# Optimization experiments

Hardware: AMD Instinct MI355X
Metric: run time of the kernel (lower is better)

Reference implementation:

```python
import jax
import jax.numpy as jnp
from jax import lax

D_MODEL = 2048
BATCH = 1
SEQ = 16384
DEPTH = 2

MLA_HEADS = D_MODEL // 256
MLA_NOPE_DIM = 128
MLA_ROPE_DIM = 64
MLA_V_DIM = 128
Q_LORA = D_MODEL // 4
KV_LORA = D_MODEL // 8
SWA_HEADS = D_MODEL // 256
SWA_KV_HEADS = SWA_HEADS // 4
SWA_HEAD_DIM = 128
WINDOW = 128
Q_BLOCK = 128
ROPE_THETA = 10000.0
MLA_OUT = MLA_HEADS * MLA_V_DIM
SWA_OUT = SWA_HEADS * SWA_HEAD_DIM
D_MIX = MLA_OUT + SWA_OUT
C_Q_END = Q_LORA
C_KV_END = C_Q_END + KV_LORA
K_PE_END = C_KV_END + MLA_ROPE_DIM
Q_S_END = K_PE_END + SWA_HEADS * SWA_HEAD_DIM
K_S_END = Q_S_END + SWA_KV_HEADS * SWA_HEAD_DIM
IN_COLS = K_S_END + SWA_KV_HEADS * SWA_HEAD_DIM
D_FF_DENSE = 5632
N_EXPERTS = 8
TOP_K = 2
D_FF_EXPERT = 7168
MOE_BLOCK = 512
N_DENSE = (DEPTH + 1) // 2
N_MOE = DEPTH // 2
ALPHA = (2 * DEPTH) ** 0.25
BETA = (8 * DEPTH) ** -0.25
LN_EPS = 1e-5
RMS_EPS = 1e-6
NEG_INF = -1e30


def layer_norm(x, g, b):
    xf = x.astype(jnp.float32)
    mu = jnp.mean(xf, axis=-1, keepdims=True)
    var = jnp.mean(jnp.square(xf - mu), axis=-1, keepdims=True)
    y = (xf - mu) * lax.rsqrt(var + LN_EPS) * g.astype(jnp.float32) + b.astype(jnp.float32)
    return y.astype(x.dtype)


def rms_norm(x, g):
    xf = x.astype(jnp.float32)
    y = xf * lax.rsqrt(jnp.mean(jnp.square(xf), axis=-1, keepdims=True) + RMS_EPS) * g.astype(jnp.float32)
    return y.astype(x.dtype)


def rope_tables(seq, dim):
    inv_freq = ROPE_THETA ** (-jnp.arange(0, dim, 2, dtype=jnp.float32) / dim)
    ang = jnp.arange(seq, dtype=jnp.float32)[:, None] * inv_freq[None, :]
    return jnp.cos(ang), jnp.sin(ang)


def apply_rope(t, cos, sin):
    tf = t.astype(jnp.float32)
    t1, t2 = jnp.split(tf, 2, axis=-1)
    c = cos[None, :, None, :]
    s = sin[None, :, None, :]
    return jnp.concatenate([t1 * c - t2 * s, t2 * c + t1 * s], axis=-1).astype(t.dtype)


def mla_attention(q_nope, q_pe, k_nope, k_pe, v):
    B, S, H, _ = q_nope.shape
    nb = S // Q_BLOCK
    scale = (MLA_NOPE_DIM + MLA_ROPE_DIM) ** -0.5
    qn = q_nope.reshape(B, nb, Q_BLOCK, H, MLA_NOPE_DIM).transpose(1, 0, 2, 3, 4)
    qp = q_pe.reshape(B, nb, Q_BLOCK, H, MLA_ROPE_DIM).transpose(1, 0, 2, 3, 4)

    def one_block(args):
        qn_b, qp_b = args
        s = (jnp.einsum('bqhd,bkhd->bhqk', qn_b, k_nope, preferred_element_type=jnp.float32)
             + jnp.einsum('bqhr,bkr->bhqk', qp_b, k_pe, preferred_element_type=jnp.float32)) * scale
        p = jax.nn.softmax(s, axis=-1).astype(v.dtype)
        return jnp.einsum('bhqk,bkhv->bqhv', p, v)

    o = lax.map(one_block, (qn, qp))
    return o.transpose(1, 0, 2, 3, 4).reshape(B, S, H, MLA_V_DIM)


def windowed_sink_gqa(q, k, v, sink):
    B, S, Hq, D = q.shape
    Hkv = k.shape[2]
    G = Hq // Hkv
    nb = S // Q_BLOCK
    qb = q.reshape(B, nb, Q_BLOCK, Hkv, G, D)
    pad = ((0, 0), (Q_BLOCK, Q_BLOCK), (0, 0), (0, 0))
    kp = jnp.pad(k, pad).reshape(B, nb + 2, Q_BLOCK, Hkv, D)
    vp = jnp.pad(v, pad).reshape(B, nb + 2, Q_BLOCK, Hkv, D)
    kb = jnp.concatenate([kp[:, :-2], kp[:, 1:-1], kp[:, 2:]], axis=2)
    vb = jnp.concatenate([vp[:, :-2], vp[:, 1:-1], vp[:, 2:]], axis=2)
    blk = jnp.arange(nb)[:, None] * Q_BLOCK
    qpos = blk + jnp.arange(Q_BLOCK)[None, :]
    kpos = blk - Q_BLOCK + jnp.arange(3 * Q_BLOCK)[None, :]
    mask = ((jnp.abs(qpos[:, :, None] - kpos[:, None, :]) <= WINDOW)
            & (kpos[:, None, :] >= 0) & (kpos[:, None, :] < S))
    s = jnp.einsum('bnqhgd,bnkhd->bnhgqk', qb, kb, preferred_element_type=jnp.float32) * (D ** -0.5)
    s = jnp.where(mask[None, :, None, None, :, :], s, NEG_INF)
    sink_f = sink.astype(jnp.float32).reshape(Hkv, G)[None, None, :, :, None, None]
    m = jnp.maximum(jnp.max(s, axis=-1, keepdims=True), sink_f)
    e = jnp.exp(s - m)
    p = (e / (jnp.sum(e, axis=-1, keepdims=True) + jnp.exp(sink_f - m))).astype(v.dtype)
    o = jnp.einsum('bnhgqk,bnkhd->bnqhgd', p, vb)
    return o.reshape(B, S, Hq, D)


def token_mixer(x, w_in, g_cq, w_qb, g_ckv, w_kvb, sink, g_out_mla, g_out_swa, w_out,
                cos_m, sin_m, cos_s, sin_s):
    B, S, _ = x.shape
    proj = x @ w_in
    c_q, c_kv, k_pe, q_s, k_s, v_s = jnp.split(
        proj, [C_Q_END, C_KV_END, K_PE_END, Q_S_END, K_S_END], axis=-1)
    q = (rms_norm(c_q, g_cq) @ w_qb).reshape(B, S, MLA_HEADS, MLA_NOPE_DIM + MLA_ROPE_DIM)
    q_nope = q[..., :MLA_NOPE_DIM]
    q_pe = apply_rope(q[..., MLA_NOPE_DIM:], cos_m, sin_m)
    kv = (rms_norm(c_kv, g_ckv) @ w_kvb).reshape(B, S, MLA_HEADS, MLA_NOPE_DIM + MLA_V_DIM)
    k_nope = kv[..., :MLA_NOPE_DIM]
    v_m = kv[..., MLA_NOPE_DIM:]
    k_pe = apply_rope(k_pe[:, :, None, :], cos_m, sin_m)[:, :, 0, :]
    o_mla = mla_attention(q_nope, q_pe, k_nope, k_pe, v_m).reshape(B, S, MLA_OUT)
    q_s = apply_rope(q_s.reshape(B, S, SWA_HEADS, SWA_HEAD_DIM), cos_s, sin_s)
    k_s = apply_rope(k_s.reshape(B, S, SWA_KV_HEADS, SWA_HEAD_DIM), cos_s, sin_s)
    v_s = v_s.reshape(B, S, SWA_KV_HEADS, SWA_HEAD_DIM)
    o_swa = windowed_sink_gqa(q_s, k_s, v_s, sink).reshape(B, S, SWA_OUT)
    merged = jnp.concatenate([rms_norm(o_mla, g_out_mla), rms_norm(o_swa, g_out_swa)], axis=-1)
    return merged @ w_out


def swiglu(x, wg, wu, wd):
    return (jax.nn.silu(x @ wg) * (x @ wu)) @ wd


def moe_swiglu(x, w_router, wg, wu, wd):
    B, S, D = x.shape
    N = B * S
    NK = N * TOP_K
    xf = x.reshape(N, D)
    logits = (xf @ w_router).astype(jnp.float32)
    top_l, top_e = lax.top_k(logits, TOP_K)
    gates = jax.nn.softmax(top_l, axis=-1).astype(x.dtype)
    flat_e = top_e.reshape(-1)
    flat_tok = jnp.repeat(jnp.arange(N, dtype=jnp.int32), TOP_K)
    flat_g = gates.reshape(-1)
    order = jnp.argsort(flat_e)
    se, stok, sg = flat_e[order], flat_tok[order], flat_g[order]
    counts = jnp.bincount(flat_e, length=N_EXPERTS)
    offs = jnp.cumsum(counts) - counts
    padded = (counts + MOE_BLOCK - 1) // MOE_BLOCK * MOE_BLOCK
    pad_end = jnp.cumsum(padded)
    pad_offs = pad_end - padded
    dest = pad_offs[se] + jnp.arange(NK, dtype=jnp.int32) - offs[se]
    cap = -(-NK // MOE_BLOCK) * MOE_BLOCK + N_EXPERTS * MOE_BLOCK
    n_blk = cap // MOE_BLOCK
    tok_buf = jnp.zeros((cap,), jnp.int32).at[dest].set(stok)
    gate_buf = jnp.zeros((cap,), x.dtype).at[dest].set(sg)
    blk_e = jnp.minimum(jnp.searchsorted(pad_end, jnp.arange(n_blk) * MOE_BLOCK, side='right'),
                        N_EXPERTS - 1).astype(jnp.int32)
    xs = xf[tok_buf].reshape(n_blk, MOE_BLOCK, D)

    def expert_block(args):
        xb, e = args
        return (jax.nn.silu(xb @ wg[e]) * (xb @ wu[e])) @ wd[e]

    ys = lax.map(expert_block, (xs, blk_e)).reshape(cap, D)
    out = jnp.zeros((N, D), x.dtype).at[tok_buf].add(ys * gate_buf[:, None])
    return out.reshape(B, S, D)


def setup_inputs(seed: int = 0) -> dict:
    key = jax.random.key(seed)
    ks = jax.random.split(key, 24)

    def nrm(k, shape, scale):
        return jax.random.normal(k, shape, jnp.float32) * scale

    def gain(k, shape):
        return 1.0 + 0.02 * jax.random.normal(k, shape, jnp.float32)

    x = jax.random.normal(ks[0], (BATCH, SEQ, D_MODEL), jnp.float32)
    v_cols = SWA_KV_HEADS * SWA_HEAD_DIM
    in_scale = jnp.concatenate([jnp.ones((IN_COLS - v_cols,), jnp.float32),
                                jnp.full((v_cols,), BETA, jnp.float32)])
    w_in = nrm(ks[1], (DEPTH, D_MODEL, IN_COLS), D_MODEL ** -0.5) * in_scale
    g_cq = gain(ks[2], (DEPTH, Q_LORA))
    w_qb = nrm(ks[3], (DEPTH, Q_LORA, MLA_HEADS * (MLA_NOPE_DIM + MLA_ROPE_DIM)), Q_LORA ** -0.5)
    g_ckv = gain(ks[4], (DEPTH, KV_LORA))
    kv_scale = jnp.tile(jnp.concatenate([jnp.ones((MLA_NOPE_DIM,), jnp.float32),
                                         jnp.full((MLA_V_DIM,), BETA, jnp.float32)]), MLA_HEADS)
    w_kvb = nrm(ks[5], (DEPTH, KV_LORA, MLA_HEADS * (MLA_NOPE_DIM + MLA_V_DIM)), KV_LORA ** -0.5) * kv_scale
    sink = nrm(ks[6], (DEPTH, SWA_HEADS), 0.5)
    g_out_mla = gain(ks[7], (DEPTH, MLA_OUT))
    g_out_swa = gain(ks[8], (DEPTH, SWA_OUT))
    w_out = nrm(ks[9], (DEPTH, D_MIX, D_MODEL), D_MIX ** -0.5 * BETA)
    ln1_g = gain(ks[10], (DEPTH, D_MODEL))
    ln1_b = nrm(ks[11], (DEPTH, D_MODEL), 0.02)
    dense_wg = nrm(ks[12], (N_DENSE, D_MODEL, D_FF_DENSE), D_MODEL ** -0.5 * BETA)
    dense_wu = nrm(ks[13], (N_DENSE, D_MODEL, D_FF_DENSE), D_MODEL ** -0.5 * BETA)
    dense_wd = nrm(ks[14], (N_DENSE, D_FF_DENSE, D_MODEL), D_FF_DENSE ** -0.5 * BETA)
    router_w = nrm(ks[15], (N_MOE, D_MODEL, N_EXPERTS), D_MODEL ** -0.5)
    moe_wg = nrm(ks[16], (N_MOE, N_EXPERTS, D_MODEL, D_FF_EXPERT), D_MODEL ** -0.5 * BETA)
    moe_wu = nrm(ks[17], (N_MOE, N_EXPERTS, D_MODEL, D_FF_EXPERT), D_MODEL ** -0.5 * BETA)
    moe_wd = nrm(ks[18], (N_MOE, N_EXPERTS, D_FF_EXPERT, D_MODEL), D_FF_EXPERT ** -0.5 * BETA)
    ln2_g = gain(ks[19], (DEPTH, D_MODEL))
    ln2_b = nrm(ks[20], (DEPTH, D_MODEL), 0.02)
# ... rest of the reference not shown
```

## Files before the change

### kernel.hip

```cpp
#include <hip/hip_runtime.h>
#include <cstdio>
#include <cstdint>

#define LAS __attribute__((address_space(3)))
#define GAS __attribute__((address_space(1)))
typedef unsigned short bf16_t;
typedef short bf16x8 __attribute__((ext_vector_type(8)));
typedef short s16x4 __attribute__((ext_vector_type(4)));
typedef float f32x4 __attribute__((ext_vector_type(4)));
typedef float f32x16 __attribute__((ext_vector_type(16)));
typedef unsigned u32x4 __attribute__((ext_vector_type(4)));
typedef unsigned u32x2 __attribute__((ext_vector_type(2)));

constexpr int S = 16384, D = 2048, DEPTH = 2;
constexpr int IN_COLS = 2368, IN_PAD = 2560, QCOLS = 1536, KVCOLS = 2048, QLORA = 512, KVLORA = 256;
constexpr int FF = 5632, FFE = 7168, NE = 8;
constexpr int MOE_ROWS = 34816;
constexpr float ALPHA = 1.41421356237309515f, LN_EPS = 1e-5f, RMS_EPS = 1e-6f;
constexpr float SCALE_MLA = 0.07216878364870322f, SCALE_SWA = 0.08838834764831845f;

__device__ __forceinline__ unsigned cvt_pk_bf16(float lo, float hi) { unsigned r; asm volatile("v_cvt_pk_bf16_f32 %0, %1, %2" : "=v"(r) : "v"(lo), "v"(hi)); return r; }

__device__ __forceinline__ unsigned pk_fp8x4(float a, float b, float c, float d) { int w = 0; w = __builtin_amdgcn_cvt_pk_fp8_f32(a, b, w, false); w = __builtin_amdgcn_cvt_pk_fp8_f32(c, d, w, true); return (unsigned)w; }
typedef int v6i32 __attribute__((ext_vector_type(6)));
// ... 242 lines not shown
            PG8_LDB(B0, 1, 0); PG8_SCHED; PG8_LDA(At, 1, 0); PG8_STAGE(PG8_SA(0, 1), a2 + hstep, voffA);
            PG8_WAIT_L(8); PG8_BAR; PG8_WAIT_L(0); PG8_MMA(0, 0, At, B0); PG8_BAR; PG8_SCHED;
            PG8_LDB(B1, 1, 1); PG8_STAGE(PG8_SB(1, 0), b3, voffB);
            PG8_BAR; PG8_WAIT_L(0); PG8_MMA(0, 1, At, B1); PG8_BAR;
            PG8_LDA(At, 1, 1); PG8_STAGE(PG8_SA(1, 0), a3, voffA);
            PG8_BAR; PG8_WAIT_L(0); PG8_MMA(1, 0, At, B0); PG8_BAR; PG8_SCHED;
            PG8_STAGE(PG8_SB(1, 1), b3 + hstep, voffB);
            PG8_WAIT_V(6); PG8_BAR; PG8_MMA(1, 1, At, B1); PG8_BAR;
            }
        }
        if constexpr (ALIGN_EPI) { if (wr == 0) PG8_BAR; }
        if constexpr (F8) asm volatile("s_nop 15\n\ts_nop 15" ::: "memory");
        { const int l2 = tid_opaque() & 63; E(acc, cur, wr, wc, l2 & 15, l2 >> 4); }
        if (!has_next) break;
#pragma unroll
        for (int a = 0; a < 2; ++a)
#pragma unroll
            for (int b = 0; b < 2; ++b)
#pragma unroll
                for (int m = 0; m < 4; ++m)
#pragma unroll
                    for (int n = 0; n < 2; ++n) acc[a][b][m][n] = (f32x4){0.f, 0.f, 0.f, 0.f};
        cur = nxt; cA = nA; cB = nB; ++ui; ntc = k_cnt(cur);
        if constexpr (ALIGN_EPI) { if (wr == 1) PG8_BAR; }
    }
    PG8_WAIT_V(0);
    if constexpr (!ALIGN_EPI) { if (wr == 0) PG8_BAR; }
    PG8_BAR;
#undef PG8_SA
#undef PG8_SB
#undef PG8_STAGE
#undef PG8_LDA
#undef PG8_LDB
#undef PG8_MMA
#undef PG8_CAT
#undef PG8_D6
#undef PG8_S6
#undef PG8_WAIT_V
#undef PG8_WAIT_L
#undef PG8_BAR
#undef PG8_SCHED
}

__device__ __forceinline__ u32x4 pack8(const f32x4 a, const f32x4 b) { u32x4 w; w.x = cvt_pk_bf16(a[0], a[1]); w.y = cvt_pk_bf16(a[2], a[3]); w.z = cvt_pk_bf16(b[0], b[1]); w.w = cvt_pk_bf16(b[2], b[3]); return w; }
__device__ __forceinline__ u32x2 pack4(const f32x4 a) { u32x2 w; w.x = cvt_pk_bf16(a[0], a[1]); w.y = cvt_pk_bf16(a[2], a[3]); return w; }

constexpr int RM_BITS = 4;
__device__ __forceinline__ f32x4 rmant(const f32x4 v) {
    f32x4 r;
#pragma unroll
    for (int i = 0; i < 4; ++i) r[i] = __uint_as_float((__float_as_uint(v[i]) + (1u << (22 - RM_BITS))) & ~((1u << (23 - RM_BITS)) - 1u));
    return r;
}
struct EpiInProj {
    static constexpr int MID_T = -1;
    static constexpr bool PERM = true;
    bf16_t *cq, *ckv, *kpe, *qs, *ks, *vs; float *partq, *partkv; const float *cosm, *sinm, *coss, *sins;
    __device__ __forceinline__ void operator()(const f32x4 (&acc)[2][2][4][2], const Unit& u, int wr, int wc, int fr, int fq) const {
        const int row0 = u.pm * BM + wr * 64 + fr;
#pragma unroll
        for (int bj = 0; bj < 2; ++bj) {
            const int tc0 = u.aux * BM + bj * HALF + wc * 32 + fq * 8;
            if (tc0 < 768) {
                bf16_t* base; float* part; int ld, col, ps;
                if (tc0 < 512) { base = cq; ld = 512; col = tc0; part = partq; ps = 16; } else { base = ckv; ld = 256; col = tc0 - 512; part = partkv; ps = 8; }
#pragma unroll
                for (int ai = 0; ai < 2; ++ai)
#pragma unroll
                    for (int m = 0; m < 4; ++m) { const int row = row0 + ai * HALF + m * 16; const f32x4 v0 = acc[ai][bj][m][0], v1 = acc[ai][bj][m][1];
                        *(u32x4*)(base + (size_t)row * ld + col) = pack8(v0, v1);
                        float ss = (v0[0] * v0[0] + v0[1] * v0[1]) + (v0[2] * v0[2] + v0[3] * v0[3]) + (v1[0] * v1[0] + v1[1] * v1[1]) + (v1[2] * v1[2] + v1[3] * v1[3]);
                        ss += __shfl_xor(ss, 16); ss += __shfl_xor(ss, 32);
                        if (fq == 0) part[(size_t)row * ps + (col >> 5)] = ss; }
            } else if (tc0 < 2112) {
                bf16_t* base; const float *ct, *st; int ld, col, half, tw, g;
                if (tc0 < 832) { g = (tc0 - 768) >> 3; base = kpe; ld = 64; col = 4 * g; half = 32; ct = cosm; st = sinm; tw = 32; }
                else if (tc0 < 1856) { const int j = tc0 - 832; g = (j & 127) >> 3; base = qs; ld = 1024; col = (j >> 7) * 128 + 4 * g; half = 64; ct = coss; st = sins; tw = 64; }
                else { const int j = tc0 - 1856; g = (j & 127) >> 3; base = ks; ld = 256; col = (j >> 7) * 128 + 4 * g; half = 64; ct = coss; st = sins; tw = 64; }
#pragma unroll
                for (int ai = 0; ai < 2; ++ai)
#pragma unroll
                    for (int m = 0; m < 4; ++m) { const int row = row0 + ai * HALF + m * 16; const f32x4 x1 = acc[ai][bj][m][0], x2 = acc[ai][bj][m][1];
                        const f32x4 c = *(const f32x4*)(ct + (size_t)row * tw + 4 * g), s = *(const f32x4*)(st + (size_t)row * tw + 4 * g);
                        f32x4 o1 = x1 * c - x2 * s, o2 = x2 * c + x1 * s;
                        if (tc0 < 832) { o1 = rmant(o1); o2 = rmant(o2); }
                        *(u32x2*)(base + (size_t)row * ld + col) = pack4(o1); *(u32x2*)(base + (size_t)row * ld + col + half) = pack4(o2); }
            } else if (tc0 < 2368) {
                const int col = tc0 - 2112;
#pragma unroll
                for (int ai = 0; ai < 2; ++ai)
#pragma unroll
                    for (int m = 0; m < 4; ++m) { const int row = row0 + ai * HALF + m * 16; *(u32x4*)(vs + (size_t)row * 256 + col) = pack8(acc[ai][bj][m][0], acc[ai][bj][m][1]); }
            }
        }
    }
};
struct EpiQ {
    static constexpr int MID_T = -1;
    static constexpr bool PERM = true;
    bf16_t* q; const float *partq, *cosm, *sinm;
    __device__ __forceinline__ void operator()(const f32x4 (&acc)[2][2][4][2], const Unit& u, int wr, int wc, int fr, int fq) const {
        const int row0 = u.pm * BM + wr * 64 + fr;
        float rs[2][4];
#pragma unroll
        for (int ai = 0; ai < 2; ++ai)
#pragma unroll
            for (int m = 0; m < 4; ++m) { const f32x4* p = (const f32x4*)(partq + (size_t)(row0 + ai * HALF + m * 16) * 16); const f32x4 s = (p[0] + p[1]) + (p[2] + p[3]);
                rs[ai][m] = 1.0f / sqrtf(((s[0] + s[1]) + (s[2] + s[3])) * (1.0f / 512.0f) + RMS_EPS); }
#pragma unroll
        for (int bj = 0; bj < 2; ++bj) {
            const int tc0 = u.aux * BM + bj * HALF + wc * 32 + fq * 8, head = tc0 / 192, j = tc0 - head * 192;
            if (j < 128) {
#pragma unroll
                for (int ai = 0; ai < 2; ++ai)
#pragma unroll
                    for (int m = 0; m < 4; ++m) { const int row = row0 + ai * HALF + m * 16; *(u32x4*)(q + (size_t)row * QCOLS + tc0) = pack8(rmant(acc[ai][bj][m][0] * rs[ai][m]), rmant(acc[ai][bj][m][1] * rs[ai][m])); }
            } else {
                const int g = (j - 128) >> 3, col = head * 192 + 128 + 4 * g;
#pragma unroll
                for (int ai = 0; ai < 2; ++ai)
#pragma unroll
                    for (int m = 0; m < 4; ++m) { const int row = row0 + ai * HALF + m * 16; const f32x4 x1 = acc[ai][bj][m][0] * rs[ai][m], x2 = acc[ai][bj][m][1] * rs[ai][m];
                        const f32x4 c = *(const f32x4*)(cosm + (size_t)row * 32 + 4 * g), s = *(const f32x4*)(sinm + (size_t)row * 32 + 4 * g);
                        *(u32x2*)(q + (size_t)row * QCOLS + col) = pack4(rmant(x1 * c - x2 * s)); *(u32x2*)(q + (size_t)row * QCOLS + col + 32) = pack4(rmant(x2 * c + x1 * s)); }
            }
        }
    }
};
struct EpiKV {
    static constexpr int MID_T = -1;
    static constexpr bool PERM = true;
    bf16_t* kv; const float* partkv;
    __device__ __forceinline__ void operator()(const f32x4 (&acc)[2][2][4][2], const Unit& u, int wr, int wc, int fr, int fq) const {
        const int row0 = u.pm * BM + wr * 64 + fr;
#pragma unroll
        for (int ai = 0; ai < 2; ++ai)
#pragma unroll
            for (int m = 0; m < 4; ++m) { const int row = row0 + ai * HALF + m * 16; const f32x4* p = (const f32x4*)(partkv + (size_t)row * 8); const f32x4 s = p[0] + p[1];
                const float rs = 1.0f / sqrtf(((s[0] + s[1]) + (s[2] + s[3])) * (1.0f / 256.0f) + RMS_EPS);
#pragma unroll
                for (int bj = 0; bj < 2; ++bj) { const int col = u.aux * BM + bj * HALF + wc * 32 + fq * 8; f32x4 k0 = acc[ai][bj][m][0] * rs, k1 = acc[ai][bj][m][1] * rs; k0 = rmant(k0); k1 = rmant(k1); *(u32x4*)(kv + (size_t)row * KVCOLS + col) = pack8(k0, k1); } }
    }
};
struct EpiResid {
    static constexpr int MID_T = -1;
    static constexpr bool PERM = true;
    const float* xin; float* y; float sc;
    __device__ __forceinline__ void operator()(const f32x4 (&acc)[2][2][4][2], const Unit& u, int wr, int wc, int fr, int fq) const {
        const int row0 = u.pm * BM + wr * 64 + fr;
#pragma unroll
        for (int ai = 0; ai < 2; ++ai)
#pragma unroll
            for (int m = 0; m < 4; ++m) { const size_t ro = (size_t)(row0 + ai * HALF + m * 16) * D;
#pragma unroll
                for (int bj = 0; bj < 2; ++bj) { const size_t o = ro + u.aux * BM + bj * HALF + wc * 32 + fq * 8;
                    const f32x4 a0 = *(const f32x4*)(xin + o), a1 = *(const f32x4*)(xin + o + 4);
                    *(f32x4*)(y + o) = a0 * ALPHA + acc[ai][bj][m][0] * sc; *(f32x4*)(y + o + 4) = a1 * ALPHA + acc[ai][bj][m][1] * sc; }
                asm volatile("" ::: "memory"); }
    }
};
struct EpiResidLN {
    static constexpr int MID_T = -1;
    static constexpr bool PERM = true, PROBE2 = false;
    const float* yin; float* y; float sc; const float* st; const float* g; const float* b;
    __device__ __forceinline__ void operator()(const f32x4 (&acc)[2][2][4][2], const Unit& u, int wr, int wc, int fr, int fq) const {
        const int row0 = u.pm * BM + wr * 64 + fr, col0 = u.aux * BM + wc * 32 + fq * 8;
        f32x4 gg[2][2], bb[2][2];
#pragma unroll
        for (int bj = 0; bj < 2; ++bj)
#pragma unroll
            for (int n = 0; n < 2; ++n) { gg[bj][n] = *(const f32x4*)(g + col0 + bj * HALF + 4 * n); bb[bj][n] = *(const f32x4*)(b + col0 + bj * HALF + 4 * n); }
#pragma unroll
        for (int ai = 0; ai < 2; ++ai)
#pragma unroll
            for (int m = 0; m < 4; ++m) { const int row = row0 + ai * HALF + m * 16; const size_t ro = (size_t)row * D; const float mu = st[2 * row], rs = st[2 * row + 1];
#pragma unroll
                for (int bj = 0; bj < 2; ++bj) { const size_t o = ro + col0 + bj * HALF;
                    const f32x4 a0 = *(const f32x4*)(yin + o), a1 = *(const f32x4*)(yin + o + 4);
                    const f32x4 x0 = (a0 - mu) * rs * gg[bj][0] + bb[bj][0], x1 = (a1 - mu) * rs * gg[bj][1] + bb[bj][1];
                    *(f32x4*)(y + o) = x0 * ALPHA + acc[ai][bj][m][0] * sc; *(f32x4*)(y + o + 4) = x1 * ALPHA + acc[ai][bj][m][1] * sc; }
                asm volatile("" ::: "memory"); }
    }
};
template <bool LNIN> struct EpiOutProj {
    static constexpr bool PERM = true, PROBE2 = false; static constexpr int MID_T = 16;
    const float* xin; float* y; const float* parto; const float* st; const float* g; const float* b;
    __device__ __forceinline__ void sums(int row, float& a, float& c) const { const f32x4* p = (const f32x4*)(parto + (size_t)row * 16); const f32x4 u = p[0] + p[1], v = p[2] + p[3];
        a = ((u[0] + u[1]) + (u[2] + u[3])) * (1.0f / 1024.0f) + RMS_EPS; c = ((v[0] + v[1]) + (v[2] + v[3])) * (1.0f / 1024.0f) + RMS_EPS; }
    __device__ __forceinline__ void mid(f32x4 (&acc)[2][2][4][2], const Unit& u, int wr, int wc, int fr, int fq) const {
        const int row0 = u.pm * BM + wr * 64 + fr;
#pragma unroll
        for (int ai = 0; ai < 2; ++ai)
#pragma unroll
            for (int m = 0; m < 4; ++m) { float a, c; sums(row0 + ai * HALF + m * 16, a, c); const float r = sqrtf(c / a);
#pragma unroll
                for (int bj = 0; bj < 2; ++bj) { acc[ai][bj][m][0] *= r; acc[ai][bj][m][1] *= r; } }
    }
    __device__ __forceinline__ void operator()(const f32x4 (&acc)[2][2][4][2], const Unit& u, int wr, int wc, int fr, int fq) const {
        const int row0 = u.pm * BM + wr * 64 + fr, col0 = u.aux * BM + wc * 32 + fq * 8;
        f32x4 gg[2][2], bb[2][2];
        if (LNIN) {
#pragma unroll
            for (int bj = 0; bj < 2; ++bj)
#pragma unroll
                for (int n = 0; n < 2; ++n) { gg[bj][n] = *(const f32x4*)(g + col0 + bj * HALF + 4 * n); bb[bj][n] = *(const f32x4*)(b + col0 + bj * HALF + 4 * n); }
        }
#pragma unroll
// ... 12 lines not shown
struct EpiSwiglu8 {
    static constexpr int MID_T = -1;
    static constexpr bool PERM = true;
    unsigned char* h; int ldh; float sc;
    __device__ __forceinline__ void operator()(const f32x4 (&acc)[2][2][4][2], const Unit& u, int wr, int wc, int fr, int fq) const {
        const int row0 = u.pm * BM + wr * 64 + fr, col = u.aux * HALF + wc * 32 + fq * 8;
#pragma unroll
        for (int ai = 0; ai < 2; ++ai)
#pragma unroll
            for (int m = 0; m < 4; ++m) { f32x4 r0, r1;
#pragma unroll
                for (int k = 0; k < 4; ++k) { const float g0 = acc[ai][0][m][0][k] * sc, g1 = acc[ai][0][m][1][k] * sc;
                    r0[k] = __builtin_amdgcn_fmed3f(g0 * __builtin_amdgcn_rcpf(1.0f + __builtin_amdgcn_exp2f(-1.4426950408889634f * g0)) * (acc[ai][1][m][0][k] * (sc * H8_SCALE)), -448.f, 448.f);
                    r1[k] = __builtin_amdgcn_fmed3f(g1 * __builtin_amdgcn_rcpf(1.0f + __builtin_amdgcn_exp2f(-1.4426950408889634f * g1)) * (acc[ai][1][m][1][k] * (sc * H8_SCALE)), -448.f, 448.f); }
                u32x2 w; w.x = pk_fp8x4(r0[0], r0[1], r0[2], r0[3]); w.y = pk_fp8x4(r1[0], r1[1], r1[2], r1[3]);
                *(u32x2*)(h + (size_t)(row0 + ai * HALF + m * 16) * ldh + col) = w; }
    }
};
struct EpiSwiglu6 {
    static constexpr bool PERM = true, PROBE2 = false; static constexpr int MID_T = -1;
    unsigned char* h; int ldh;
    __device__ __forceinline__ void operator()(const f32x4 (&acc)[2][2][4][2], const Unit& u, int wr, int wc, int fr, int fq) const {
#pragma unroll
        for (int ai = 0; ai < 2; ++ai) {
            float v[4][8];
#pragma unroll
            for (int m = 0; m < 4; ++m)
#pragma unroll
                for (int c = 0; c < 8; ++c) { const float g = acc[ai][0][m][c >> 2][c & 3], uu = acc[ai][1][m][c >> 2][c & 3];
                    v[m][c] = g * __builtin_amdgcn_rcpf(1.0f + __builtin_amdgcn_exp2f(-1.4426950408889634f * g)) * uu; }
            float s1[2][2][8];
#pragma unroll
            for (int mm = 0; mm < 2; ++mm)
#pragma unroll
                for (int c = 0; c < 8; ++c) { auto r = __builtin_amdgcn_permlane32_swap(__float_as_uint(v[mm][c]), __float_as_uint(v[mm + 2][c]), false, false);
                    s1[mm][0][c] = __uint_as_float(r[0]); s1[mm][1][c] = __uint_as_float(r[1]); }
            f32x16 lo, hi;
#pragma unroll
            for (int hh = 0; hh < 2; ++hh)
#pragma unroll
                for (int c = 0; c < 8; ++c) { auto r = __builtin_amdgcn_permlane16_swap(__float_as_uint(s1[0][hh][c]), __float_as_uint(s1[1][hh][c]), false, false);
                    if (hh == 0) { lo[c] = __uint_as_float(r[0]); lo[8 + c] = __uint_as_float(r[1]); } else { hi[c] = __uint_as_float(r[0]); hi[8 + c] = __uint_as_float(r[1]); } }
            unsigned sb; const u32x6 q = mx6_block(lo, hi, sb);
            unsigned char* o = h + (size_t)(u.pm * BM + ai * HALF + wr * 64 + fq * 16 + fr) * ldh + u.aux * 128 + 16 * wc;
            *(u32x4*)o = (u32x4){q[0], q[1], q[2], q[3]}; *(u32x4*)(o + 64) = (u32x4){q[4], q[5], sb, 0u};
        }
    }
};
struct EpiBf16Out {
    static constexpr int MID_T = -1;
    static constexpr bool PERM = true;
    bf16_t* o; int ld; float sc;
    __device__ __forceinline__ void operator()(const f32x4 (&acc)[2][2][4][2], const Unit& u, int wr, int wc, int fr, int fq) const {
        const int row0 = u.pm * BM + wr * 64 + fr;
#pragma unroll
        for (int ai = 0; ai < 2; ++ai)
#pragma unroll
            for (int m = 0; m < 4; ++m)
#pragma unroll
                for (int bj = 0; bj < 2; ++bj) *(u32x4*)(o + (size_t)(row0 + ai * HALF + m * 16) * ld + u.aux * BM + bj * HALF + wc * 32 + fq * 8) = pack8(acc[ai][bj][m][0] * sc, acc[ai][bj][m][1] * sc);
    }
};
struct EpiBf16OutK {
    static constexpr int MID_T = -1;
    static constexpr bool PERM = true;
    bf16_t* o; bf16_t* yp;
    __device__ __forceinline__ void operator()(const f32x4 (&acc)[2][2][4][2], const Unit& u, int wr, int wc, int fr, int fq) const {
        bf16_t* base; int ld;
        if (u.kx) { base = yp + ((size_t)(((u.kx >> 8) & 255) * 128 + (u.kx & 255) - 1) * 256 + wr * 64 + fr) * 256; ld = 256; }
        else { base = o + (size_t)(u.pm * BM + wr * 64 + fr) * D + u.aux * BM; ld = D; }
#pragma unroll
        for (int ai = 0; ai < 2; ++ai)
#pragma unroll
            for (int m = 0; m < 4; ++m)
#pragma unroll
                for (int bj = 0; bj < 2; ++bj) *(u32x4*)(base + (size_t)(ai * HALF + m * 16) * ld + bj * HALF + wc * 32 + fq * 8) = pack8(acc[ai][bj][m][0], acc[ai][bj][m][1]);
    }
};
}

namespace att {
constexpr int NW = 8, QBLK = 32, KVBLK = 64;
constexpr float THR = 8.f;
constexpr int SHM_V = KVBLK * 128 * 2, SHM_K = KVBLK * 272, SHM_P = KVBLK * 144;
constexpr int OFF_V = 0, OFF_K = 3 * SHM_V, OFF_P = OFF_K + 2 * SHM_K,     OFF_WS = OFF_P + 2 * SHM_P, OFF_QP = OFF_WS + NW * 64 * 4, SHM_ATTN = OFF_QP + NW * 4096;
typedef LAS const char* lptr;
typedef short v4i16_t __attribute__((ext_vector_type(4)));
#define SBAR() __builtin_amdgcn_sched_barrier(0)
#define PIN(x) asm volatile("" : "+v"(x))
__device__ __forceinline__ int crow(int r, int hi) { return (r & 3) + 8 * (r >> 2) + 4 * hi; }
__device__ __forceinline__ bf16x8 ldk(lptr p) { return *(const LAS bf16x8*)p; }
__device__ __forceinline__ s16x4 vtr(lptr p) { return __builtin_bit_cast(s16x4, __builtin_amdgcn_ds_read_tr16_b64_v4i16((LAS v4i16_t*)p)); }
__device__ __forceinline__ int v_st(int k, int c) { const int kk = (k & ~0xC) | ((k & 4) << 1) | ((k & 8) >> 1); return ((kk >> 3) * 4 + (c >> 5)) * 512 + ((kk & 7) * 32 + (c & 31)) * 2; }
__device__ __forceinline__ int v_rd_base(int lane) { return ((lane & 3) << 3) | (((lane >> 2) & 3) << 6) | (((lane >> 4) & 1) << 5) | (((lane >> 5) & 1) << 8); }
__device__ __forceinline__ bf16x8 pk4(float a0, float a1, float a2, float a3, float a4, float a5, float a6, float a7) {
  const unsigned x0 = cvt_pk_bf16(a0, a1), x1 = cvt_pk_bf16(a2, a3), y0 = cvt_pk_bf16(a4, a5), y1 = cvt_pk_bf16(a6, a7);
  auto r0 = __builtin_amdgcn_permlane32_swap(x0, y0, false, false); auto r1 = __builtin_amdgcn_permlane32_swap(x1, y1, false, false);
  u32x4 w = {r0[0], r1[0], r0[1], r1[1]}; return __builtin_bit_cast(bf16x8, w);
}
constexpr int PD = 4;
template <int NQ>
__device__ __forceinline__ bf16x8 kfrag(lptr kb, lptr pb, int n) { const int d0 = n >> 1, h = n & 1; return d0 < 8 ? ldk(kb + h * (32 * 272) + d0 * 32) : ldk(pb + h * (32 * 144) + (d0 - 8) * 32); }
template <int NQ, bool DO_QK, bool DO_FIN>
__device__ __forceinline__ void phaseA(f32x16& C0, f32x16& C1, const f32x16& P0, const f32x16& P1, float alphaP, float& l_reg, bf16x8 (&pa)[4],
                                       lptr kb, lptr pb, lptr qp, const bf16x8 (&qr)[8]) {
  constexpr int NF = 2 * NQ;
  float s0 = 0.f, s1 = 0.f, s2 = 0.f, s3 = 0.f;
  bf16x8 f[NF + PD]; bf16x8 qx[NQ > 8 ? NQ - 8 : 1];
  if (DO_QK) {
#pragma unroll
    for (int n = 0; n < PD; ++n) f[n] = kfrag<NQ>(kb, pb, n);
  }
#pragma unroll
  for (int n = 0; n < NF; ++n) {
    if (DO_QK) {
      const int d0 = n >> 1;
      if (n + PD < NF) f[n + PD] = kfrag<NQ>(kb, pb, n + PD);
      if (NQ > 8) { const int dq = (n + PD) >> 1; if (((n + PD) & 1) == 0 && dq >= 8 && dq < NQ) qx[dq - 8 < 0 ? 0 : dq - 8] = ldk(qp + (dq - 8) * 1024); }
      const bf16x8 qf = (d0 < 8) ? qr[d0 < 8 ? d0 : 0] : qx[d0 >= 8 ? d0 - 8 : 0];
      if (n == 0)            C0 = __builtin_amdgcn_mfma_f32_32x32x16_bf16(f[n], qf, f32x16{}, 0, 0, 0);
      else if (n == 1)       C1 = __builtin_amdgcn_mfma_f32_32x32x16_bf16(f[n], qf, f32x16{}, 0, 0, 0);
      else if ((n & 1) == 0) C0 = __builtin_amdgcn_mfma_f32_32x32x16_bf16(f[n], qf, C0, 0, 0, 0);
      else                   C1 = __builtin_amdgcn_mfma_f32_32x32x16_bf16(f[n], qf, C1, 0, 0, 0);
    }
    if (DO_FIN) {
#pragma unroll
      for (int e = n * 32 / NF; e < (n + 1) * 32 / NF; ++e) { const float v = e < 16 ? P0[e & 15] : P1[e & 15]; if ((e & 3) == 0) s0 += v; else if ((e & 3) == 1) s1 += v; else if ((e & 3) == 2) s2 += v; else s3 += v; }
      PIN(s0); PIN(s1); PIN(s2); PIN(s3);
      if (n == NF / 8)     { pa[0] = pk4(P0[0], P0[1], P0[2], P0[3], P0[4], P0[5], P0[6], P0[7]); PIN(pa[0]); }
      if (n == 3 * NF / 8) { pa[1] = pk4(P0[8], P0[9], P0[10], P0[11], P0[12], P0[13], P0[14], P0[15]); PIN(pa[1]); }
      if (n == 5 * NF / 8) { pa[2] = pk4(P1[0], P1[1], P1[2], P1[3], P1[4], P1[5], P1[6], P1[7]); PIN(pa[2]); }
      if (n == 7 * NF / 8) { pa[3] = pk4(P1[8], P1[9], P1[10], P1[11], P1[12], P1[13], P1[14], P1[15]); PIN(pa[3]); }
    }
    SBAR();
  }
  if (DO_FIN) { float ps = (s0 + s1) + (s2 + s3); auto rr = __builtin_amdgcn_permlane32_swap(__float_as_uint(ps), __float_as_uint(ps), false, false);
    ps = __uint_as_float(rr[0]) + __uint_as_float(rr[1]); l_reg = l_reg * alphaP + ps; }
}
template <bool MASK, bool DO_PV, bool DO_SM>
__device__ __forceinline__ void phaseB(f32x16 (&o)[4], const bf16x8 (&pa)[4], f32x16& C0, f32x16& C1, float& m_reg, float& alpha, lptr vb, float Cs, float thr_raw, int qi, int k0, int hi) {
  s16x4 vl[16 + PD], vh[16 + PD];
  if (DO_PV) {
#pragma unroll
    for (int n = 0; n < PD; ++n) { const int d0 = n & 3, ks = n >> 2; vl[n] = vtr(vb + d0 * 512 + ks * 4096); vh[n] = vtr(vb + d0 * 512 + ks * 4096 + 2048); }
  }
  float mx = -3.0e38f, mnC = 0.f;
#pragma unroll
  for (int n = 0; n < 16; ++n) {
    if (DO_PV) {
      const int d0 = n & 3, ks = n >> 2;
      if (n + PD < 16) { const int d1 = (n + PD) & 3, k1 = (n + PD) >> 2; vl[n + PD] = vtr(vb + d1 * 512 + k1 * 4096); vh[n + PD] = vtr(vb + d1 * 512 + k1 * 4096 + 2048); }
      const bf16x8 vf = (bf16x8){vl[n][0], vl[n][1], vl[n][2], vl[n][3], vh[n][0], vh[n][1], vh[n][2], vh[n][3]};
      o[d0] = __builtin_amdgcn_mfma_f32_32x32x16_bf16(pa[ks], vf, o[d0], 0, 0, 0);
    }
    if (DO_SM) {
      if (n < 4) {
#pragma unroll
        for (int e = n * 8; e < n * 8 + 8; ++e) {
          if (MASK) { const int d = qi - (k0 + (e < 16 ? 0 : 32) + crow(e & 15, hi)); if (d > 128 || d < -128) { if (e < 16) C0[e & 15] = -1e30f; else C1[e & 15] = -1e30f; } }
          mx = fmaxf(mx, e < 16 ? C0[e & 15] : C1[e & 15]); }
        PIN(mx);
      } else if (n == 4) {
        auto rr = __builtin_amdgcn_permlane32_swap(__float_as_uint(mx), __float_as_uint(mx), false, false);
        const float pmax = fmaxf(__uint_as_float(rr[0]), __uint_as_float(rr[1]));
        const bool keep = __all(pmax - m_reg <= thr_raw);
        const float mn = keep ? m_reg : fmaxf(m_reg, pmax);
        alpha = __builtin_amdgcn_exp2f((m_reg - mn) * Cs); m_reg = mn; mnC = -mn * Cs; PIN(alpha); PIN(mnC);
      } else {
#pragma unroll
        for (int e = (n - 5) * 32 / 11; e < (n - 4) * 32 / 11; ++e) {
          if (e < 16) C0[e] = __builtin_amdgcn_exp2f(fmaf(C0[e], Cs, mnC)); else C1[e - 16] = __builtin_amdgcn_exp2f(fmaf(C1[e - 16], Cs, mnC)); }
        if ((n - 5) * 32 / 11 < 16) PIN(C0); if ((n - 4) * 32 / 11 > 16) PIN(C1);
      }
    }
    SBAR();
  }
}

template <int DQK, bool MASK, int LDQ, int LDK, int LDP, int LDV, int LDO>
__device__ __forceinline__ void attn_body(const bf16_t* __restrict__ Qb, const bf16_t* __restrict__ Kb, const bf16_t* __restrict__ Pb, const bf16_t* __restrict__ Vb,
                                          bf16_t* __restrict__ Ob, float* __restrict__ ssq, int q0, int kstart, int NT, float scale, float sink_raw, LAS char* lds) {
  constexpr int NQ = DQK / 16;
  const float Cs = scale * 1.4426950408889634f, thr_raw = THR / scale;
  const int tid = tid_opaque(), wid = tid >> 6, lane = tid & 63, r32 = lane & 31, hi = lane >> 5;
  LAS char* V_lds = lds + OFF_V; LAS char* K_lds = lds + OFF_K; LAS char* P_lds = lds + OFF_P;
  LAS float* ws = (LAS float*)(lds + OFF_WS) + wid * 64; LAS float* li_l = ws; LAS float* al_l = ws + 32;
  float m_reg = MASK ? sink_raw : -1e30f, l_reg = MASK ? 1.f : 0.f; f32x16 o[4] = {}; bf16x8 qr[8];
  const bf16_t* Qw = Qb + (long)(wid * QBLK + r32) * LDQ + hi * 8;
  LAS char* Qp = lds + OFF_QP + wid * 4096 + lane * 16;
#pragma unroll
  for (int d0 = 0; d0 < 8; ++d0) qr[d0] = *reinterpret_cast<const bf16x8*>(Qw + d0 * 16);
  if (NQ > 8) {
#pragma unroll
    for (int d0 = 0; d0 < NQ - 8; ++d0) *(LAS bf16x8*)(Qp + d0 * 1024) = *reinterpret_cast<const bf16x8*>(Qw + 128 + d0 * 16);
  }
  const int sr = tid >> 4, sc = (tid & 15) * 8, vst0 = v_st(sr, sc), vst1 = v_st(32 + sr, sc);
  const int pr = tid >> 3, pc = (tid & 7) * 8;
  const lptr kb0 = (lptr)K_lds + r32 * 272 + hi * 16, pb0 = (lptr)P_lds + r32 * 144 + hi * 16, vb0 = (lptr)V_lds + v_rd_base(lane);
  const int qi = q0 + wid * QBLK + r32;
  bf16x8 vs0, vs1, ks0, ks1, ps0;
  const unsigned voff0 = sr * LDV + sc, voff1 = (32 + sr) * LDV + sc, koff0 = sr * LDK + sc, koff1 = (32 + sr) * LDK + sc, poff = pr * LDP + pc;
#define SLOAD(k0) do { const bf16_t* Vt = Vb + (long)(k0) * LDV; const bf16_t* Kt = Kb + (long)(k0) * LDK; \
    vs0 = *reinterpret_cast<const bf16x8*>(Vt + voff0); vs1 = *reinterpret_cast<const bf16x8*>(Vt + voff1); \
    ks0 = *reinterpret_cast<const bf16x8*>(Kt + koff0); ks1 = *reinterpret_cast<const bf16x8*>(Kt + koff1); \
    if (NQ > 8) { const bf16_t* Pt = Pb + (long)(k0) * LDP; ps0 = *reinterpret_cast<const bf16x8*>(Pt + poff); } } while (0)
#define SWRITE(kb_, vo_) do { *(LAS bf16x8*)(V_lds + (vo_) + vst0) = vs0; *(LAS bf16x8*)(V_lds + (vo_) + vst1) = vs1; \
    *(LAS bf16x8*)(K_lds + (kb_) * SHM_K + sr * 272 + sc * 2) = ks0; *(LAS bf16x8*)(K_lds + (kb_) * SHM_K + (32 + sr) * 272 + sc * 2) = ks1; \
    if (NQ > 8) *(LAS bf16x8*)(P_lds + (kb_) * SHM_P + pr * 144 + pc * 2) = ps0; } while (0)
#define SWAIT() asm volatile("s_waitcnt vmcnt(0)" ::: "memory")
#define RESC(a) do { if (__any((a) < 1.f)) { if (hi == 0) al_l[r32] = (a); asm volatile("s_waitcnt lgkmcnt(0)" ::: "memory"); \
    _Pragma("unroll") for (int d = 0; d < 4; ++d) _Pragma("unroll") for (int r = 0; r < 16; ++r) o[d][r] *= al_l[crow(r, hi)]; } } while (0)
#define ROTV() do { const int t_ = vprev; vprev = vcur; vcur = vnext; vnext = t_; } while (0)
  f32x16 pA0, pA1, pB0, pB1; float alA = 1.f, alB = 1.f; bf16x8 pa[4];
  int vprev = 0, vcur = SHM_V, vnext = 2 * SHM_V;
  SLOAD(kstart); SWAIT(); SWRITE(0, 0); __syncthreads();
  SLOAD(kstart + KVBLK);
  phaseA<NQ, true, false>(pA0, pA1, pA0, pA1, 1.f, l_reg, pa, kb0, pb0, (lptr)Qp, qr);
  SWAIT(); SWRITE(1, SHM_V);
  phaseB<MASK, false, true>(o, pa, pA0, pA1, m_reg, alA, vb0, Cs, thr_raw, qi, kstart, hi);
  __syncthreads();
  for (int j = 1; j + 1 < NT; j += 2) {
    SBAR(); SLOAD(kstart + (j + 1) * KVBLK); SBAR();
    phaseA<NQ, true, true>(pB0, pB1, pA0, pA1, alA, l_reg, pa, kb0 + SHM_K, pb0 + SHM_P, (lptr)Qp, qr);
    SWAIT(); SWRITE(0, vnext);
    phaseB<MASK, true, true>(o, pa, pB0, pB1, m_reg, alB, vb0 + vprev, Cs, thr_raw, qi, kstart + j * KVBLK, hi);
    RESC(alB); ROTV(); __syncthreads();
    SBAR(); if (j + 2 < NT) SLOAD(kstart + (j + 2) * KVBLK); SBAR();
    phaseA<NQ, true, true>(pA0, pA1, pB0, pB1, alB, l_reg, pa, kb0, pb0, (lptr)Qp, qr);
    if (j + 2 < NT) { SWAIT(); SWRITE(1, vnext); }
    phaseB<MASK, true, true>(o, pa, pA0, pA1, m_reg, alA, vb0 + vprev, Cs, thr_raw, qi, kstart + (j + 1) * KVBLK, hi);
    RESC(alA); ROTV(); __syncthreads();
  }
  SBAR(); phaseA<NQ, true, true>(pB0, pB1, pA0, pA1, alA, l_reg, pa, kb0 + SHM_K, pb0 + SHM_P, (lptr)Qp, qr);
  phaseB<MASK, true, true>(o, pa, pB0, pB1, m_reg, alB, vb0 + vprev, Cs, thr_raw, qi, kstart + (NT - 1) * KVBLK, hi);
  RESC(alB); ROTV();
  phaseA<NQ, false, true>(pA0, pA1, pB0, pB1, alB, l_reg, pa, kb0, pb0, (lptr)Qp, qr);
  phaseB<MASK, true, false>(o, pa, pA0, pA1, m_reg, alA, vb0 + vprev, Cs, thr_raw, qi, 0, hi);
  if (hi == 0) li_l[r32] = l_reg; asm volatile("s_waitcnt lgkmcnt(0)" ::: "memory");
  bf16_t* Ow = Ob + (long)(wid * QBLK) * LDO;
#pragma unroll
  for (int r = 0; r < 16; ++r) { const int orow = crow(r, hi); const float rl = __builtin_amdgcn_rcpf(li_l[orow]); float sq = 0.f;
#pragma unroll
    for (int d0 = 0; d0 < 4; ++d0) { const float v = o[d0][r] * rl; sq += v * v; Ow[(long)orow * LDO + d0 * 32 + r32] = (bf16_t)(cvt_pk_bf16(v, v) & 0xffffu); }
#pragma unroll
    for (int s = 1; s < 32; s <<= 1) sq += __shfl_xor(sq, s);
    if (r32 == 0) ssq[(long)(wid * QBLK + orow) * 16] = sq; }
  __syncthreads();
#undef SLOAD
#undef SWRITE
#undef SWAIT
#undef RESC
#undef ROTV
}
#undef SBAR
#undef PIN
}

constexpr int NWAVES = 8;
#ifndef PROBE_ATT
#define PROBE_ATT 1
#endif
#ifndef PROBE_PRO
#define PROBE_PRO 1
#endif
#ifndef PROBE_MOEUP
#define PROBE_MOEUP 1
#endif
constexpr int RING_BYTES = 133120;
constexpr int MISC_OFF = 139264, LDS_BYTES = 147456;
static_assert(att::SHM_ATTN <= MISC_OFF && RING_BYTES <= MISC_OFF, "LDS map");
constexpr int NPHASE = 21;

__device__ const float INVF[64] = {
 1.000000000e+00f, 8.659643531e-01f, 7.498942018e-01f, 6.493816376e-01f, 5.623413324e-01f, 4.869675338e-01f, 4.216965139e-01f, 3.651741147e-01f, 3.162277639e-01f, 2.738419771e-01f, 2.371373773e-01f, 2.053525001e-01f, 1.778279394e-01f, 1.539926529e-01f, 1.333521456e-01f, 1.154781953e-01f,
 1.000000015e-01f, 8.659642935e-02f, 7.498942316e-02f, 6.493816525e-02f, 5.623413250e-02f, 4.869675264e-02f, 4.216964915e-02f, 3.651741147e-02f, 3.162277490e-02f, 2.738419548e-02f, 2.371373773e-02f, 2.053525113e-02f, 1.778279431e-02f, 1.539926510e-02f, 1.333521400e-02f, 1.154781971e-02f,
 9.999999776e-03f, 8.659643121e-03f, 7.498942316e-03f, 6.493816152e-03f, 5.623413250e-03f, 4.869675264e-03f, 4.216964822e-03f, 3.651741194e-03f, 3.162277630e-03f, 2.738419687e-03f, 2.371373819e-03f, 2.053525066e-03f, 1.778279431e-03f, 1.539926510e-03f, 1.333521446e-03f, 1.154782018e-03f,
 1.000000047e-03f, 8.659643354e-04f, 7.498941850e-04f, 6.493816036e-04f, 5.623413017e-04f, 4.869675322e-04f, 4.216965172e-04f, 3.651741135e-04f, 3.162277571e-04f, 2.738419571e-04f, 2.371373703e-04f, 2.053525095e-04f, 1.778279402e-04f, 1.539926598e-04f, 1.333521504e-04f, 1.154782003e-04f };

struct Args { const float* in[21]; float* out; unsigned char* ws; int ph_lo, ph_hi; };

__device__ __forceinline__ float wave_sum(float v) {
#pragma unroll
    for (int o = 1; o < 64; o <<= 1) v += __shfl_xor(v, o);
    return v;
}
__device__ __forceinline__ void sincos_acc(float ang, float& sn, float& cs) {
    const double a = (double)ang;
    const double n = __builtin_rint(a * 0.63661977236758134308);
    double r = __builtin_fma(-n, 1.57079632679489655800, a); r = __builtin_fma(-n, 6.12323399573676603587e-17, r);
    const double r2 = r * r;
    double sp = 1.0 / 6227020800.0; sp = __builtin_fma(sp, r2, -1.0 / 39916800.0); sp = __builtin_fma(sp, r2, 1.0 / 362880.0); sp = __builtin_fma(sp, r2, -1.0 / 5040.0);
// ... 527 lines not shown
```

Measured before the change: 5.959 ms.

## Store MLA rope q/k parts as FP8 and use scaled FP8 MFMA for rope dot

The decoupled rotary parts of MLA queries and keys are now written as FP8 (e4m3) bytes instead of bf16, halving their storage and load traffic. Inside the attention kernel the rope component of QK is computed with a single 32x32x64 scaled FP8 MFMA per accumulator instead of four bf16 MFMAs, and the LDS tile for the rope keys shrinks. The aim is to cut memory traffic and matrix instructions in the dense MLA attention. The cost is reduced precision on the rope logits. The previous mantissa-rounding (rmant) emulation on these values is dropped.

```diff
diff --git a/kernel.hip b/kernel.hip
--- a/kernel.hip
+++ b/kernel.hip
@@ -348,9 +348,10 @@
 #pragma unroll
                     for (int m = 0; m < 4; ++m) { const int row = row0 + ai * HALF + m * 16; const f32x4 x1 = acc[ai][bj][m][0], x2 = acc[ai][bj][m][1];
                         const f32x4 c = *(const f32x4*)(ct + (size_t)row * tw + 4 * g), s = *(const f32x4*)(st + (size_t)row * tw + 4 * g);
-                        f32x4 o1 = x1 * c - x2 * s, o2 = x2 * c + x1 * s;
-                        if (tc0 < 832) { o1 = rmant(o1); o2 = rmant(o2); }
-                        *(u32x2*)(base + (size_t)row * ld + col) = pack4(o1); *(u32x2*)(base + (size_t)row * ld + col + half) = pack4(o2); }
+                        const f32x4 o1 = x1 * c - x2 * s, o2 = x2 * c + x1 * s;
+                        if (tc0 < 832) { unsigned char* kp = (unsigned char*)kpe + (size_t)row * 64 + col;
+                            *(unsigned*)kp = pk_fp8x4(o1[0], o1[1], o1[2], o1[3]); *(unsigned*)(kp + 32) = pk_fp8x4(o2[0], o2[1], o2[2], o2[3]); }
+                        else { *(u32x2*)(base + (size_t)row * ld + col) = pack4(o1); *(u32x2*)(base + (size_t)row * ld + col + half) = pack4(o2); } }
             } else if (tc0 < 2368) {
                 const int col = tc0 - 2112;
 #pragma unroll
@@ -388,7 +389,8 @@
 #pragma unroll
                     for (int m = 0; m < 4; ++m) { const int row = row0 + ai * HALF + m * 16; const f32x4 x1 = acc[ai][bj][m][0] * rs[ai][m], x2 = acc[ai][bj][m][1] * rs[ai][m];
                         const f32x4 c = *(const f32x4*)(cosm + (size_t)row * 32 + 4 * g), s = *(const f32x4*)(sinm + (size_t)row * 32 + 4 * g);
-                        *(u32x2*)(q + (size_t)row * QCOLS + col) = pack4(rmant(x1 * c - x2 * s)); *(u32x2*)(q + (size_t)row * QCOLS + col + 32) = pack4(rmant(x2 * c + x1 * s)); }
+                        const f32x4 r1 = x1 * c - x2 * s, r2 = x2 * c + x1 * s; unsigned char* q8 = (unsigned char*)(q + (size_t)row * QCOLS + head * 192 + 128) + 4 * g;
+                        *(unsigned*)q8 = pk_fp8x4(r1[0], r1[1], r1[2], r1[3]); *(unsigned*)(q8 + 32) = pk_fp8x4(r2[0], r2[1], r2[2], r2[3]); }
             }
         }
     }
@@ -567,7 +569,8 @@
 namespace att {
 constexpr int NW = 8, QBLK = 32, KVBLK = 64;
 constexpr float THR = 8.f;
-constexpr int SHM_V = KVBLK * 128 * 2, SHM_K = KVBLK * 272, SHM_P = KVBLK * 144;
+constexpr int PPITCH = 80;
+constexpr int SHM_V = KVBLK * 128 * 2, SHM_K = KVBLK * 272, SHM_P = KVBLK * PPITCH;
 constexpr int OFF_V = 0, OFF_K = 3 * SHM_V, OFF_P = OFF_K + 2 * SHM_K,     OFF_WS = OFF_P + 2 * SHM_P, OFF_QP = OFF_WS + NW * 64 * 4, SHM_ATTN = OFF_QP + NW * 4096;
 typedef LAS const char* lptr;
 typedef short v4i16_t __attribute__((ext_vector_type(4)));
@@ -584,29 +587,36 @@
   u32x4 w = {r0[0], r1[0], r0[1], r1[1]}; return __builtin_bit_cast(bf16x8, w);
 }
 constexpr int PD = 4;
-template <int NQ>
-__device__ __forceinline__ bf16x8 kfrag(lptr kb, lptr pb, int n) { const int d0 = n >> 1, h = n & 1; return d0 < 8 ? ldk(kb + h * (32 * 272) + d0 * 32) : ldk(pb + h * (32 * 144) + (d0 - 8) * 32); }
+__device__ __forceinline__ bf16x8 kfrag(lptr kb, int n) { const int d0 = n >> 1, h = n & 1; return ldk(kb + h * (32 * 272) + d0 * 32); }
+typedef int v8i32_t __attribute__((ext_vector_type(8)));
+__device__ __forceinline__ v8i32_t cat8(const bf16x8 a, const bf16x8 b) { return __builtin_bit_cast(v8i32_t, __builtin_shufflevector(__builtin_bit_cast(u32x4, a), __builtin_bit_cast(u32x4, b), 0, 1, 2, 3, 4, 5, 6, 7)); }
 template <int NQ, bool DO_QK, bool DO_FIN>
 __device__ __forceinline__ void phaseA(f32x16& C0, f32x16& C1, const f32x16& P0, const f32x16& P1, float alphaP, float& l_reg, bf16x8 (&pa)[4],
                                        lptr kb, lptr pb, lptr qp, const bf16x8 (&qr)[8]) {
-  constexpr int NF = 2 * NQ;
+  constexpr bool R8 = NQ > 8;
+  constexpr int NN = 16, NF = NN + (R8 ? 2 : 0);
   float s0 = 0.f, s1 = 0.f, s2 = 0.f, s3 = 0.f;
-  bf16x8 f[NF + PD]; bf16x8 qx[NQ > 8 ? NQ - 8 : 1];
+  bf16x8 f[NN + PD]; bf16x8 ra[2][2], rq[2];
   if (DO_QK) {
 #pragma unroll
-    for (int n = 0; n < PD; ++n) f[n] = kfrag<NQ>(kb, pb, n);
+    for (int n = 0; n < PD; ++n) f[n] = kfrag(kb, n);
   }
 #pragma unroll
   for (int n = 0; n < NF; ++n) {
     if (DO_QK) {
-      const int d0 = n >> 1;
-      if (n + PD < NF) f[n + PD] = kfrag<NQ>(kb, pb, n + PD);
-      if (NQ > 8) { const int dq = (n + PD) >> 1; if (((n + PD) & 1) == 0 && dq >= 8 && dq < NQ) qx[dq - 8 < 0 ? 0 : dq - 8] = ldk(qp + (dq - 8) * 1024); }
-      const bf16x8 qf = (d0 < 8) ? qr[d0 < 8 ? d0 : 0] : qx[d0 >= 8 ? d0 - 8 : 0];
-      if (n == 0)            C0 = __builtin_amdgcn_mfma_f32_32x32x16_bf16(f[n], qf, f32x16{}, 0, 0, 0);
-      else if (n == 1)       C1 = __builtin_amdgcn_mfma_f32_32x32x16_bf16(f[n], qf, f32x16{}, 0, 0, 0);
-      else if ((n & 1) == 0) C0 = __builtin_amdgcn_mfma_f32_32x32x16_bf16(f[n], qf, C0, 0, 0, 0);
-      else                   C1 = __builtin_amdgcn_mfma_f32_32x32x16_bf16(f[n], qf, C1, 0, 0, 0);
+      if (n < NN) {
+        if (n + PD < NN) f[n + PD] = kfrag(kb, n + PD);
+        if (R8) { if (n == 9) { rq[0] = ldk(qp); rq[1] = ldk(qp + 1024); } if (n == 11) { ra[0][0] = ldk(pb); ra[0][1] = ldk(pb + 16); } if (n == 13) { ra[1][0] = ldk(pb + 32 * PPITCH); ra[1][1] = ldk(pb + 32 * PPITCH + 16); } }
+        const bf16x8 qf = qr[n >> 1];
+        if (n == 0)            C0 = __builtin_amdgcn_mfma_f32_32x32x16_bf16(f[n], qf, f32x16{}, 0, 0, 0);
+        else if (n == 1)       C1 = __builtin_amdgcn_mfma_f32_32x32x16_bf16(f[n], qf, f32x16{}, 0, 0, 0);
+        else if ((n & 1) == 0) C0 = __builtin_amdgcn_mfma_f32_32x32x16_bf16(f[n], qf, C0, 0, 0, 0);
+        else                   C1 = __builtin_amdgcn_mfma_f32_32x32x16_bf16(f[n], qf, C1, 0, 0, 0);
+      } else if (R8) {
+        const int h = n - NN;
+        if (h == 0) C0 = __builtin_amdgcn_mfma_scale_f32_32x32x64_f8f6f4(cat8(ra[0][0], ra[0][1]), cat8(rq[0], rq[1]), C0, 0, 0, 0, 0x7F7F7F7F, 0, 0x7F7F7F7F);
+        else        C1 = __builtin_amdgcn_mfma_scale_f32_32x32x64_f8f6f4(cat8(ra[1][0], ra[1][1]), cat8(rq[0], rq[1]), C1, 0, 0, 0, 0x7F7F7F7F, 0, 0x7F7F7F7F);
+      }
     }
     if (DO_FIN) {
 #pragma unroll
@@ -676,22 +686,22 @@
 #pragma unroll
   for (int d0 = 0; d0 < 8; ++d0) qr[d0] = *reinterpret_cast<const bf16x8*>(Qw + d0 * 16);
   if (NQ > 8) {
-#pragma unroll
-    for (int d0 = 0; d0 < NQ - 8; ++d0) *(LAS bf16x8*)(Qp + d0 * 1024) = *reinterpret_cast<const bf16x8*>(Qw + 128 + d0 * 16);
+    const unsigned char* q8 = (const unsigned char*)(Qb + (long)(wid * QBLK + r32) * LDQ + 128) + hi * 32;
+    *(LAS u32x4*)(Qp) = *reinterpret_cast<const u32x4*>(q8); *(LAS u32x4*)(Qp + 1024) = *reinterpret_cast<const u32x4*>(q8 + 16);
   }
   const int sr = tid >> 4, sc = (tid & 15) * 8, vst0 = v_st(sr, sc), vst1 = v_st(32 + sr, sc);
   const int pr = tid >> 3, pc = (tid & 7) * 8;
-  const lptr kb0 = (lptr)K_lds + r32 * 272 + hi * 16, pb0 = (lptr)P_lds + r32 * 144 + hi * 16, vb0 = (lptr)V_lds + v_rd_base(lane);
+  const lptr kb0 = (lptr)K_lds + r32 * 272 + hi * 16, pb0 = (lptr)P_lds + r32 * PPITCH + hi * 32, vb0 = (lptr)V_lds + v_rd_base(lane);
   const int qi = q0 + wid * QBLK + r32;
-  bf16x8 vs0, vs1, ks0, ks1, ps0;
+  bf16x8 vs0, vs1, ks0, ks1; u32x2 ps0;
   const unsigned voff0 = sr * LDV + sc, voff1 = (32 + sr) * LDV + sc, koff0 = sr * LDK + sc, koff1 = (32 + sr) * LDK + sc, poff = pr * LDP + pc;
 #define SLOAD(k0) do { const bf16_t* Vt = Vb + (long)(k0) * LDV; const bf16_t* Kt = Kb + (long)(k0) * LDK; \
     vs0 = *reinterpret_cast<const bf16x8*>(Vt + voff0); vs1 = *reinterpret_cast<const bf16x8*>(Vt + voff1); \
     ks0 = *reinterpret_cast<const bf16x8*>(Kt + koff0); ks1 = *reinterpret_cast<const bf16x8*>(Kt + koff1); \
-    if (NQ > 8) { const bf16_t* Pt = Pb + (long)(k0) * LDP; ps0 = *reinterpret_cast<const bf16x8*>(Pt + poff); } } while (0)
+    if (NQ > 8) { const unsigned char* Pt = (const unsigned char*)Pb + (long)(k0) * LDP; ps0 = *reinterpret_cast<const u32x2*>(Pt + poff); } } while (0)
 #define SWRITE(kb_, vo_) do { *(LAS bf16x8*)(V_lds + (vo_) + vst0) = vs0; *(LAS bf16x8*)(V_lds + (vo_) + vst1) = vs1; \
     *(LAS bf16x8*)(K_lds + (kb_) * SHM_K + sr * 272 + sc * 2) = ks0; *(LAS bf16x8*)(K_lds + (kb_) * SHM_K + (32 + sr) * 272 + sc * 2) = ks1; \
-    if (NQ > 8) *(LAS bf16x8*)(P_lds + (kb_) * SHM_P + pr * 144 + pc * 2) = ps0; } while (0)
+    if (NQ > 8) *(LAS u32x2*)(P_lds + (kb_) * SHM_P + pr * PPITCH + pc) = ps0; } while (0)
 #define SWAIT() asm volatile("s_waitcnt vmcnt(0)" ::: "memory")
 #define RESC(a) do { if (__any((a) < 1.f)) { if (hi == 0) al_l[r32] = (a); asm volatile("s_waitcnt lgkmcnt(0)" ::: "memory"); \
     _Pragma("unroll") for (int d = 0; d < 4; ++d) _Pragma("unroll") for (int r = 0; r < 16; ++r) o[d][r] *= al_l[crow(r, hi)]; } } while (0)
```

New measurement: 5.765 ms. 3.2% less time.
